# Kernel tuning notes

Measured on AMD Instinct MI355X. Metric: run time of the kernel, lower is better.

The kernel has to match this reference:

```python
import jax, jax.numpy as jnp
from jax import lax
import numpy as np


D_MODEL = 1024
BATCH = 8
SEQ = 4096
DEPTH = 2

NSA_HEADS = 8
NSA_GROUPS = 2
NSA_HPG = NSA_HEADS // NSA_GROUPS
NSA_DK = 64
CMP_LEN = 32
CMP_STRIDE = 16
CMP_HID = 256
SLC_BLOCK = 64
SLC_TOPN = 16
WINDOW = 512
Q_BLOCK = 128
SGU_CHUNK = 128
SGU_GROUPS = 4
SGU_WIDTH = 512
SGU_GROUP_DIM = SGU_WIDTH // SGU_GROUPS
RWKV_HEADS = 8
RWKV_HEAD_DIM = 64
RWKV_WIDTH = RWKV_HEADS * RWKV_HEAD_DIM
DECAY_LORA = 64
AAA_LORA = 64
MV_LORA = 32
GATE_LORA = 128
N_BRANCH = 3
BRANCH_WIDTH = 512
D_FF = 2816
MACARON_WEIGHT = 0.5
RMS_EPS = 1e-6
LN_EPS = 1e-5
LNX_EPS = 64e-5
NEG_INF = -1e30
FORCE_SCORE = 1e4

NSA_SPLITS = (NSA_HEADS * NSA_DK,) + (NSA_GROUPS * NSA_DK,) * 6 + (3 * NSA_HEADS,)
RWKV_SPLITS = (RWKV_WIDTH,) * 3 + (DECAY_LORA, AAA_LORA, GATE_LORA)
RWKV_COLS = sum(RWKV_SPLITS)
IN_SPLITS = (sum(NSA_SPLITS), 2 * SGU_WIDTH, RWKV_COLS, N_BRANCH * D_MODEL)
IN_COLS = sum(IN_SPLITS)


def _split(z, sizes):
    return jnp.split(z, np.cumsum(sizes)[:-1].tolist(), axis=-1)


def rms_norm(x, g):
    xf = x.astype(jnp.float32)
    y = xf * lax.rsqrt(jnp.mean(jnp.square(xf), -1, keepdims=True) + RMS_EPS)
    return (y * g).astype(x.dtype)


def layer_norm(x, g, b):
    xf = x.astype(jnp.float32)
    mu = xf.mean(-1, keepdims=True)
    var = jnp.mean(jnp.square(xf - mu), -1, keepdims=True)
    return ((xf - mu) * lax.rsqrt(var + LN_EPS) * g + b).astype(x.dtype)


def _pre(x, g, m):
    return rms_norm(x, g) * (1 + m[:, 1][:, None]) + m[:, 0][:, None]


def _swiglu(h, w_in, w_out):
    w_gate, w_up = w_in[:, :D_FF], w_in[:, D_FF:]
    return (jax.nn.silu(h @ w_gate) * (h @ w_up)) @ w_out


def _alibi_slopes():
    h = np.arange(1, NSA_HEADS + 1, dtype=np.float32)
    return jnp.asarray(2.0 ** (-8.0 * h / NSA_HEADS), jnp.float32).reshape(NSA_GROUPS, NSA_HPG)


def _masked_softmax(s, valid):
    s = jnp.where(valid, s, NEG_INF)
    return jnp.where(valid, jax.nn.softmax(s, axis=-1), 0.0)


def _selection_map(n_cmp, n_slc):
    rs, rc = SLC_BLOCK // CMP_STRIDE, CMP_LEN // CMP_STRIDE
    j = np.arange(n_slc)[:, None, None]
    i = np.broadcast_to(rs * j - np.arange(rs)[None, :, None] - np.arange(rc)[None, None, :], (n_slc, rs, rc))
    jj = np.broadcast_to(j, i.shape)
    ok = (i >= 0) & (i < n_cmp)
    m = np.zeros((n_cmp, n_slc), np.float32)
    np.add.at(m, (i[ok], jj[ok]), 1.0)
    return jnp.asarray(m)


def _compress(blk, pe, w1, w2):
    B, n, L, G, DK = blk.shape
    blk = (blk + pe[:, None, :]).transpose(0, 1, 3, 2, 4).reshape(B, n, G, L * DK)
    return jax.nn.silu(blk @ w1) @ w2


def nsa_mixer(p, k_w1, k_w2, k_pe, v_w1, v_w2, v_pe):
    B, S, _ = p.shape
    G, HPG, DK = NSA_GROUPS, NSA_HPG, NSA_DK
    f32 = jnp.float32
    q, kc, vc, ks, vs, kw, vw, gt = _split(p, NSA_SPLITS)
    q = (q * NSA_DK ** -0.5).reshape(B, S, G, HPG, DK)
    kc, vc, ks, vs, kw, vw = [z.reshape(B, S, G, DK) for z in (kc, vc, ks, vs, kw, vw)]
    gt = jax.nn.sigmoid(gt.astype(f32)).reshape(B, S, G, HPG, 3)
    n_cmp = (S - CMP_LEN) // CMP_STRIDE + 1
    cmp_idx = np.arange(n_cmp)[:, None] * CMP_STRIDE + np.arange(CMP_LEN)[None, :]
    kc = _compress(kc[:, cmp_idx], k_pe, k_w1, k_w2)
    vc = _compress(vc[:, cmp_idx], v_pe, v_w1, v_w2)
    cmp_end = jnp.asarray(cmp_idx[:, -1], jnp.int32)
    n_slc = S // SLC_BLOCK
    n_top = min(SLC_TOPN, n_slc)
    sel_map = _selection_map(n_cmp, n_slc)
    ks = ks.reshape(B, n_slc, SLC_BLOCK, G, DK).transpose(0, 3, 1, 2, 4)
    vs = vs.reshape(B, n_slc, SLC_BLOCK, G, DK).transpose(0, 3, 1, 2, 4)
    pad = ((0, 0), (WINDOW, 0), (0, 0), (0, 0))
    kw, vw = jnp.pad(kw, pad), jnp.pad(vw, pad)
    slopes = _alibi_slopes()
    b_ix = jnp.arange(B)[:, None, None, None]
    g_ix = jnp.arange(G)[None, :, None, None]
    slc_ids = jnp.arange(n_slc, dtype=jnp.int32)
    n_qb = S // Q_BLOCK

    def to_blocks(z):
        return jnp.moveaxis(z.reshape((B, n_qb, Q_BLOCK) + z.shape[2:]), 1, 0)

    def one_block(args):
        qb, gb, s0 = args
        t = s0 + jnp.arange(Q_BLOCK, dtype=jnp.int32)
        d_c = (t[:, None] - cmp_end[None, :]).astype(f32)
        s_c = jnp.einsum('bqghd,bngd->bghqn', qb, kc, preferred_element_type=f32)
        p_c = _masked_softmax(s_c - slopes[:, :, None, None] * d_c, d_c >= 0)
        o_c = jnp.einsum('bghqn,bngd->bqghd', p_c.astype(vc.dtype), vc, preferred_element_type=f32)
        imp = jnp.einsum('bghqn,nj->bgqj', p_c, sel_map)
        cur = (t // SLC_BLOCK)[:, None]
        forced = (slc_ids == 0) | (slc_ids == cur) | (slc_ids == cur - 1)
        live = slc_ids * SLC_BLOCK <= t[:, None]
        imp = jnp.where(forced, FORCE_SCORE, jnp.where(live, imp, NEG_INF))
        _, sel = lax.top_k(imp, n_top)
        k_sel = ks[b_ix, g_ix, sel].reshape(B, G, Q_BLOCK, n_top * SLC_BLOCK, DK)
        v_sel = vs[b_ix, g_ix, sel].reshape(B, G, Q_BLOCK, n_top * SLC_BLOCK, DK)
        pos_s = (sel[..., None] * SLC_BLOCK + jnp.arange(SLC_BLOCK, dtype=jnp.int32)).reshape(B, G, Q_BLOCK, n_top * SLC_BLOCK)
        d_s = (t[:, None] - pos_s).astype(f32)[:, :, None]
        s_s = jnp.einsum('bqghd,bgqkd->bghqk', qb, k_sel, preferred_element_type=f32)
        p_s = _masked_softmax(s_s - slopes[:, :, None, None] * d_s, d_s >= 0)
        o_s = jnp.einsum('bghqk,bgqkd->bqghd', p_s.astype(v_sel.dtype), v_sel, preferred_element_type=f32)
        k_win = lax.dynamic_slice_in_dim(kw, s0, WINDOW + Q_BLOCK, axis=1)
        v_win = lax.dynamic_slice_in_dim(vw, s0, WINDOW + Q_BLOCK, axis=1)
        pos_w = s0 - WINDOW + jnp.arange(WINDOW + Q_BLOCK, dtype=jnp.int32)
        d_w = t[:, None] - pos_w[None, :]
        valid_w = (d_w >= 0) & (d_w < WINDOW) & (pos_w[None, :] >= 0)
        s_w = jnp.einsum('bqghd,bkgd->bghqk', qb, k_win, preferred_element_type=f32)
        p_w = _masked_softmax(s_w - slopes[:, :, None, None] * d_w.astype(f32), valid_w)
        o_w = jnp.einsum('bghqk,bkgd->bqghd', p_w.astype(v_win.dtype), v_win, preferred_element_type=f32)
        o = gb[..., 0:1] * o_c + gb[..., 1:2] * o_s + gb[..., 2:3] * o_w
        return o.reshape(B, Q_BLOCK, NSA_HEADS * NSA_DK).astype(p.dtype)

    starts = jnp.arange(n_qb, dtype=jnp.int32) * Q_BLOCK
    out = lax.map(one_block, (to_blocks(q), to_blocks(gt), starts))
    return jnp.moveaxis(out, 0, 1).reshape(B, S, NSA_HEADS * NSA_DK)


def sgu_mixer(p, ln_g, ln_b, w_s, b_s):
    B, S, _ = p.shape
    u, v = jnp.split(jax.nn.gelu(p), 2, axis=-1)
    v = layer_norm(v, ln_g, ln_b)
    v = v.reshape(B, S // SGU_CHUNK, SGU_CHUNK, SGU_GROUPS, SGU_GROUP_DIM)
    causal = jnp.tril(jnp.ones((SGU_CHUNK, SGU_CHUNK), dtype=bool))
    w = jnp.where(causal, w_s, 0).astype(v.dtype)
    s = jnp.einsum('gts,bnsgc->bntgc', w, v) + b_s.T[:, :, None]
    return u * s.reshape(B, S, SGU_WIDTH)


def rwkv7_mixer(p, mu, w0, w2, a0, a2, g2, k_k, k_a, r_k, lnx_g, lnx_b, v_first, v_res):
    B, S, _ = p.shape
    H, N = RWKV_HEADS, RWKV_HEAD_DIM
    f32 = jnp.float32
    p_prev = jnp.pad(p, ((0, 0), (1, 0), (0, 0)))[:, :-1]
    p = p + (p_prev - p) * mu
    r, k, v, wd, ad, gd = _split(p, RWKV_SPLITS)
    w = -jax.nn.softplus(-(w0 + jnp.tanh(wd) @ w2)) - 0.5
    a = jax.nn.sigmoid(a0 + ad @ a2)
    g = jax.nn.sigmoid(gd) @ g2
    if v_res is None:
        v_first = v
    else:
        v0, v1, v2 = v_res
        v = v + (v_first - v) * jax.nn.sigmoid(v0 + (v @ v1) @ v2)

    def heads(z):
        return z.astype(f32).reshape(B, S, H, N)

    kk = heads(k * k_k)
    kk = kk / jnp.maximum(jnp.linalg.norm(kk, axis=-1, keepdims=True), 1e-12)
    k = k * (1 + (a - 1) * k_a)
    rh, kh, vh, ah = heads(r), heads(k), heads(v), heads(a)
    decay = jnp.exp(-jnp.exp(heads(w)))
    xs = tuple(jnp.moveaxis(z, 1, 0) for z in (rh, decay, kh, vh, -kk, kk * ah))

    def step(state, inp):
        r_t, w_t, k_t, v_t, a_t, b_t = inp
        sa = jnp.einsum('bhij,bhj->bhi', state, a_t)
        state = state * w_t[:, :, None, :] + sa[..., None] * b_t[:, :, None, :] + v_t[..., None] * k_t[:, :, None, :]
        return state, jnp.einsum('bhij,bhj->bhi', state, r_t)

    _, y = lax.scan(step, jnp.zeros((B, H, N, N), f32), xs)
    y = jnp.moveaxis(y, 0, 1)
    mean = y.mean(-1, keepdims=True)
    var = jnp.mean(jnp.square(y - mean), -1, keepdims=True)
    y = ((y - mean) * lax.rsqrt(var + LNX_EPS)).reshape(B, S, RWKV_WIDTH) * lnx_g + lnx_b
    bonus = (jnp.sum(rh * kh * r_k, -1, keepdims=True) * vh).reshape(B, S, RWKV_WIDTH)
    y = (y + bonus) * g
    return y.astype(p.dtype), v_first


def setup_inputs(seed: int = 0) -> dict:
    key = jax.random.key(seed)
    ks = iter(jax.random.split(key, 40))
    L, D = DEPTH, D_MODEL

    def nrm(shape, s):
        return s * jax.random.normal(next(ks), shape, jnp.float32)

    return {
        'x': nrm((BATCH, SEQ, D), 1.0),
        'c': nrm((BATCH, D), 1.0),
        'ada_w': nrm((L, D, 9 * D), 0.5 * D ** -0.5),
        'ada_b': nrm((L, 9 * D), 0.02),
        'pre_g': 1.0 + nrm((L, 3, D), 0.1),
        'post_g': 1.0 + nrm((L, 3, D), 0.1),
        'ffn_w_in': nrm((L, 2, D, 2 * D_FF), D ** -0.5),
# ... rest of the reference not shown
```

## Files before the change

kernel.hip:

```cpp
#include <hip/hip_runtime.h>
#include <hip/hip_cooperative_groups.h>
#include <cstdio>
#include <cstdint>
namespace cg = cooperative_groups;

#ifndef COOP
#define COOP 1
#endif

typedef unsigned short u16;
using bf16x8 = __attribute__((ext_vector_type(8))) short;
using f32x4 = __attribute__((ext_vector_type(4))) float;

constexpr int T = 32768, D = 1024, SEQ = 4096, DFF = 2816;
constexpr int PS1 = 2072, PS2 = 3328;
constexpr int MIXC = 7192, MIXN = 4120;
constexpr size_t OFF_P1 = 0;
constexpr size_t OFF_P2 = OFF_P1 + (size_t)T * PS1 * 2;
constexpr size_t OFF_H = OFF_P2 + (size_t)T * PS2 * 2;
constexpr size_t OFF_WMIX = OFF_H + (size_t)T * 1024 * 2;
constexpr size_t OFF_WG = OFF_WMIX + (size_t)4224 * 1024 * 2;
constexpr size_t OFF_WB = OFF_WG + (size_t)3072 * 1024 * 2;
constexpr size_t OFF_WO = OFF_WB + (size_t)3 * 1024 * 512 * 2;
constexpr size_t OFF_W1 = OFF_WO + (size_t)1024 * 1024 * 2;
constexpr size_t OFF_WIN = OFF_W1 + (size_t)2 * 256 * 2048 * 2;
constexpr size_t OFF_WOUT = OFF_WIN + (size_t)5632 * 1024 * 2;
constexpr size_t OFF_VFIRST = OFF_WOUT + (size_t)1024 * 2816 * 2;
constexpr size_t OFF_VT = OFF_VFIRST + (size_t)T * 512 * 2;
constexpr size_t OFF_MOD = OFF_VT + (size_t)2 * 8 * 2 * 64 * 4096 * 2;
constexpr size_t OFF_PB = OFF_MOD + (size_t)2 * 8 * 9216 * 4;
constexpr size_t OFF_HID = OFF_PB + (size_t)1024 * 1792 * 2;
constexpr size_t OFF_KC = OFF_HID + (size_t)2 * 4096 * 256 * 2;
constexpr size_t OFF_VC = OFF_KC + (size_t)8 * 2 * 256 * 64 * 2;
constexpr size_t OFF_LV = OFF_VC + (size_t)8 * 2 * 64 * 256 * 2;
constexpr size_t OFF_CNT = OFF_LV + (size_t)T * 32 * 4;
constexpr size_t WS_END = OFF_CNT + 4096;
constexpr size_t OFF_ACT = OFF_P1;
constexpr size_t OFF_YF = OFF_ACT + (size_t)T * DFF * 2;
constexpr size_t OFF_H2 = OFF_P2;
constexpr size_t OFF_MERGED = OFF_P2;
constexpr size_t OFF_YM = OFF_MERGED + (size_t)T * 1024 * 2;
constexpr size_t OFF_YC = OFF_H;

constexpr int SMEM_BYTES = 73728;

struct Params { const float* in[35]; float* out; char* ws; };

__device__ __forceinline__ int tidx() { int t = __builtin_amdgcn_workitem_id_x(); asm volatile("" : "+v"(t)); return t; }
__device__ __forceinline__ void gbar(unsigned* cnt, unsigned target) {
  asm volatile("s_waitcnt vmcnt(0) lgkmcnt(0)" ::: "memory");
  __syncthreads();
  if (tidx() == 0) {
    __builtin_amdgcn_fence(__ATOMIC_RELEASE, "agent");
    asm volatile("s_waitcnt vmcnt(0)" ::: "memory");
    __hip_atomic_fetch_add(cnt, 1u, __ATOMIC_RELAXED, __HIP_MEMORY_SCOPE_AGENT);
    while (__hip_atomic_load(cnt, __ATOMIC_RELAXED, __HIP_MEMORY_SCOPE_AGENT) < target) __builtin_amdgcn_s_sleep(1);
    __builtin_amdgcn_fence(__ATOMIC_ACQUIRE, "agent");
    asm volatile("s_waitcnt vmcnt(0)" ::: "memory");
  }
  __syncthreads();
}
__device__ __forceinline__ float dpp_sum16(float v) {
  v += __int_as_float(__builtin_amdgcn_update_dpp(0, __float_as_int(v), 0xB1, 0xF, 0xF, true));
  v += __int_as_float(__builtin_amdgcn_update_dpp(0, __float_as_int(v), 0x4E, 0xF, 0xF, true));
  v += __int_as_float(__builtin_amdgcn_update_dpp(0, __float_as_int(v), 0x141, 0xF, 0xF, true));
  v += __int_as_float(__builtin_amdgcn_update_dpp(0, __float_as_int(v), 0x140, 0xF, 0xF, true));
  return v;
}
__device__ __forceinline__ float bf2f(u16 u) { return __uint_as_float(((unsigned)u) << 16); }
__device__ __forceinline__ u16 f2bf(float f) { __bf16 r = (__bf16)f; return *(u16*)&r; }
typedef __attribute__((ext_vector_type(2))) float f2_t;
typedef __attribute__((ext_vector_type(2))) __bf16 b2_t;
__device__ __forceinline__ unsigned pack2(float a, float b) { f2_t v = {a, b}; b2_t r = __builtin_convertvector(v, b2_t); return *(unsigned*)&r; }
__device__ __forceinline__ float sigmoidf_(float x) { return 1.f / (1.f + __expf(-x)); }
__device__ __forceinline__ float siluf_(float x) { return x / (1.f + __expf(-x)); }
__device__ __forceinline__ float geluf_(float x) { float u = 0.7978845608028654f * (x + 0.044715f * x * x * x); return x / (1.f + __expf(-2.f * u)); }
__device__ __forceinline__ float tanhf_(float x) { return 1.f - 2.f / (1.f + __expf(2.f * x)); }
__device__ __forceinline__ float wave_sum(float v) {
#pragma unroll
  for (int o = 32; o >= 1; o >>= 1) v += __shfl_xor(v, o);
  return v;
}
__device__ __forceinline__ f32x4 mfma16(bf16x8 a, bf16x8 b, f32x4 c) { return __builtin_amdgcn_mfma_f32_16x16x32_bf16(a, b, c, 0, 0, 0); }

__device__ __forceinline__ void conv_w(const float* src, int ld, int K, u16* dst, int NR, int nvalid, int coff, int kind, char* smem) {
  float* tl = (float*)smem;
  const int tid = tidx();
  const int ktn = K >> 6, ntile = (NR >> 6) * ktn;
  for (int tix = blockIdx.x; tix < ntile; tix += gridDim.x) {
    const int R0 = (tix / ktn) << 6, k0 = (tix % ktn) << 6;
    const int c = tid & 63, kq = tid >> 6;
    const int R = R0 + c;
    int sc; bool ok;
    if (kind == 0) { sc = coff + R; ok = R < nvalid; }
    else { int ntl = R >> 7, w = (R >> 6) & 1, n = (R >> 4) & 3, r = R & 15; sc = ((n >= 2) ? DFF : 0) + ntl * 64 + w * 32 + (n & 1) * 16 + r; ok = true; }
#pragma unroll 4
    for (int i = 0; i < 16; ++i) {
      int k = k0 + kq * 16 + i;
      tl[c * 65 + kq * 16 + i] = ok ? src[(size_t)k * ld + sc] : 0.f;
    }
    __syncthreads();
    {
      const int r = tid >> 2, ks = tid & 3;
      const float* s = tl + r * 65 + ks * 16;
      uint4 o0, o1;
      o0.x = pack2(s[0], s[1]); o0.y = pack2(s[2], s[3]); o0.z = pack2(s[4], s[5]); o0.w = pack2(s[6], s[7]);
      o1.x = pack2(s[8], s[9]); o1.y = pack2(s[10], s[11]); o1.z = pack2(s[12], s[13]); o1.w = pack2(s[14], s[15]);
      uint4* dp = (uint4*)(dst + (size_t)(R0 + r) * K + k0 + ks * 16);
      dp[0] = o0; dp[1] = o1;
    }
    __syncthreads();
  }
}

__device__ __forceinline__ void conv_ffn(const Params& p, int l, int f, char* smem) {
  conv_w(p.in[6] + (size_t)(l * 2 + f) * D * (2 * DFF), 2 * DFF, D, (u16*)(p.ws + OFF_WIN), 5632, 5632, 0, 1, smem);
  conv_w(p.in[7] + (size_t)(l * 2 + f) * DFF * D, D, DFF, (u16*)(p.ws + OFF_WOUT), 1024, 1024, 0, 0, smem);
}
__device__ __forceinline__ void conv_mix(const Params& p, int l, char* smem) {
  const float* mw = p.in[8] + (size_t)l * D * MIXC;
  conv_w(mw, MIXC, D, (u16*)(p.ws + OFF_WMIX), 4224, MIXN, 0, 0, smem);
  conv_w(mw, MIXC, D, (u16*)(p.ws + OFF_WG), 3072, 3072, MIXN, 0, smem);
  for (int i = 0; i < 3; ++i)
    conv_w(p.in[9] + (size_t)(l * 3 + i) * 512 * D, D, 512, (u16*)(p.ws + OFF_WB) + (size_t)i * 1024 * 512, 1024, 1024, 0, 0, smem);
  conv_w(p.in[10] + (size_t)l * D * D, D, D, (u16*)(p.ws + OFF_WO), 1024, 1024, 0, 0, smem);
  conv_w(p.in[11] + (size_t)l * 2048 * 256, 256, 2048, (u16*)(p.ws + OFF_W1), 256, 256, 0, 0, smem);
  conv_w(p.in[14] + (size_t)l * 2048 * 256, 256, 2048, (u16*)(p.ws + OFF_W1) + (size_t)256 * 2048, 256, 256, 0, 0, smem);
}

__device__ __forceinline__ void phase_mod(const Params& p, char* smem) {
  float* cond = (float*)smem;
  float* red = cond + 8192;
  const int tid = tidx();
  float* MOD = (float*)(p.ws + OFF_MOD);
  for (int item = blockIdx.x; item < 288; item += gridDim.x) {
    for (int e = tid; e < 8192; e += 256) cond[e] = siluf_(p.in[1][e]);
    __syncthreads();
    const int l = item / 144, n0 = (item % 144) * 64, col = n0 + (tid & 63), kq = tid >> 6;
    float acc[8];
#pragma unroll
    for (int b = 0; b < 8; ++b) acc[b] = 0.f;
    const float* w = p.in[2] + (size_t)l * D * 9216 + col;
#pragma unroll 4
    for (int k = kq * 256; k < kq * 256 + 256; ++k) {
      float wv = w[(size_t)k * 9216];
#pragma unroll
      for (int b = 0; b < 8; ++b) acc[b] += cond[b * 1024 + k] * wv;
    }
#pragma unroll
    for (int b = 0; b < 8; ++b) red[(kq * 8 + b) * 64 + (tid & 63)] = acc[b];
    __syncthreads();
    for (int e = tid; e < 512; e += 256) {
      int b = e >> 6, c = e & 63;
      float s = red[(0 * 8 + b) * 64 + c] + red[(1 * 8 + b) * 64 + c] + red[(2 * 8 + b) * 64 + c] + red[(3 * 8 + b) * 64 + c];
      MOD[(size_t)(l * 8 + b) * 9216 + n0 + c] = s + p.in[3][(size_t)l * 9216 + n0 + c];
    }
    __syncthreads();
  }
}

__device__ __forceinline__ void phase_norm(const float* xin, float* xout, const u16* y, const float* postg, const float* gate, float wgt,
                           const float* preg, const float* shift, const float* scale, u16* h) {
  const int lane = tidx() & 63, wid = tidx() >> 6;
  for (int row = blockIdx.x * 4 + wid; row < T; row += gridDim.x * 4) {
    const int b = row >> 12;
    float4 xv[4];
#pragma unroll
    for (int i = 0; i < 4; ++i) xv[i] = *(const float4*)(xin + (size_t)row * D + i * 256 + lane * 4);
    if (y) {
      float yv[4][4]; float ss = 0.f;
#pragma unroll
      for (int i = 0; i < 4; ++i) {
        uint2 u = *(const uint2*)(y + (size_t)row * D + i * 256 + lane * 4);
        yv[i][0] = bf2f((u16)(u.x & 0xffff)); yv[i][1] = bf2f((u16)(u.x >> 16));
        yv[i][2] = bf2f((u16)(u.y & 0xffff)); yv[i][3] = bf2f((u16)(u.y >> 16));
        ss += yv[i][0] * yv[i][0] + yv[i][1] * yv[i][1] + yv[i][2] * yv[i][2] + yv[i][3] * yv[i][3];
      }
      ss = wave_sum(ss);
      const float rs = rsqrtf(ss * (1.f / 1024.f) + 1e-6f) * wgt;
#pragma unroll
      for (int i = 0; i < 4; ++i) {
        const int c = i * 256 + lane * 4;
        float4 g = *(const float4*)(gate + (size_t)b * 9216 + c);
        float4 pg = *(const float4*)(postg + c);
        xv[i].x += g.x * yv[i][0] * rs * pg.x; xv[i].y += g.y * yv[i][1] * rs * pg.y;
        xv[i].z += g.z * yv[i][2] * rs * pg.z; xv[i].w += g.w * yv[i][3] * rs * pg.w;
      }
    }
    if (xout) {
#pragma unroll
      for (int i = 0; i < 4; ++i) *(float4*)(xout + (size_t)row * D + i * 256 + lane * 4) = xv[i];
    }
    if (h) {
      float ss = 0.f;
#pragma unroll
      for (int i = 0; i < 4; ++i) ss += xv[i].x * xv[i].x + xv[i].y * xv[i].y + xv[i].z * xv[i].z + xv[i].w * xv[i].w;
      ss = wave_sum(ss);
      const float rs = rsqrtf(ss * (1.f / 1024.f) + 1e-6f);
#pragma unroll
      for (int i = 0; i < 4; ++i) {
        const int c = i * 256 + lane * 4;
        float4 pg = *(const float4*)(preg + c);
        float4 sh = *(const float4*)(shift + (size_t)b * 9216 + c);
        float4 sc = *(const float4*)(scale + (size_t)b * 9216 + c);
        uint2 o;
        o.x = pack2(xv[i].x * rs * pg.x * (1.f + sc.x) + sh.x, xv[i].y * rs * pg.y * (1.f + sc.y) + sh.y);
        o.y = pack2(xv[i].z * rs * pg.z * (1.f + sc.z) + sh.z, xv[i].w * rs * pg.w * (1.f + sc.w) + sh.w);
        *(uint2*)(h + (size_t)row * D + c) = o;
      }
    }
// ... 448 lines not shown
          s += t4.x * v1[c * 32 + j] + t4.y * v1[(c + 1) * 32 + j] + t4.z * v1[(c + 2) * 32 + j] + t4.w * v1[(c + 3) * 32 + j];
        }
        lv[r * 32 + j] = s;
      }
      __syncthreads();
    }
    {
      float aw[2][16], aa[2][16], am[2][16];
#pragma unroll
      for (int c = 0; c < 2; ++c)
#pragma unroll
        for (int r = 0; r < 16; ++r) { aw[c][r] = 0.f; aa[c][r] = 0.f; am[c][r] = 0.f; }
#pragma unroll 2
      for (int i = 0; i < 64; i += 4) {
        float wv[2][4], av[2][4];
#pragma unroll
        for (int c = 0; c < 2; ++c)
#pragma unroll
          for (int u = 0; u < 4; ++u) { wv[c][u] = w2[(i + u) * 512 + tid + c * 256]; av[c][u] = a2[(i + u) * 512 + tid + c * 256]; }
#pragma unroll
        for (int r = 0; r < 16; ++r) {
          const float4 tw = *(const float4*)(twd + r * 64 + i);
          const float4 ta = *(const float4*)(adl + r * 64 + i);
#pragma unroll
          for (int c = 0; c < 2; ++c) {
            aw[c][r] += tw.x * wv[c][0] + tw.y * wv[c][1] + tw.z * wv[c][2] + tw.w * wv[c][3];
            aa[c][r] += ta.x * av[c][0] + ta.y * av[c][1] + ta.z * av[c][2] + ta.w * av[c][3];
          }
        }
      }
      if (l > 0) {
        const float* v2 = p.in[34];
#pragma unroll 2
        for (int j = 0; j < 32; j += 4) {
          float vv[2][4];
#pragma unroll
          for (int c = 0; c < 2; ++c)
#pragma unroll
            for (int u = 0; u < 4; ++u) vv[c][u] = v2[(j + u) * 512 + tid + c * 256];
#pragma unroll
          for (int r = 0; r < 16; ++r) {
            const float4 t4 = *(const float4*)(lv + r * 32 + j);
#pragma unroll
            for (int c = 0; c < 2; ++c) am[c][r] += t4.x * vv[c][0] + t4.y * vv[c][1] + t4.z * vv[c][2] + t4.w * vv[c][3];
          }
        }
      }
#pragma unroll
      for (int c = 0; c < 2; ++c) {
        const int ch = tid + c * 256;
        const float w0v = w0[ch], a0v = a0[ch], kkv = kkp[ch], kav = kap[ch];
        const float v0v = (l > 0) ? p.in[32][ch] : 0.f;
        float kval[16];
#pragma unroll
        for (int r = 0; r < 16; ++r) kval[r] = bf2f(P2[(size_t)(tok0 + r) * PS2 + 512 + ch]);
#pragma unroll
        for (int r = 0; r < 16; ++r) {
          u16* row = P2 + (size_t)(tok0 + r) * PS2;
          const float wpre = w0v + aw[c][r];
          const float nx = -wpre;
          const float sp = fmaxf(nx, 0.f) + __logf(1.f + __expf(-fabsf(nx)));
          const float w = -sp - 0.5f;
          const float decay = __expf(-__expf(w));
          const float a = sigmoidf_(a0v + aa[c][r]);
          const float kk = kval[r] * kkv;
          const float ss = wave_sum(kk * kk);
          const float kkn = kk / fmaxf(sqrtf(ss), 1e-12f);
          row[1792 + ch] = f2bf(decay);
          row[2304 + ch] = f2bf(kkn);
          row[2816 + ch] = f2bf(kkn * a);
          row[512 + ch] = f2bf(kval[r] * (1.f + (a - 1.f) * kav));
          if (l > 0) {
            const float v = vsh[r * 512 + ch];
            const float vf = bf2f(VF[(size_t)(tok0 + r) * 512 + ch]);
            row[1024 + ch] = f2bf(v + (vf - v) * sigmoidf_(v0v + am[c][r]));
          }
        }
      }
    }
    __syncthreads();
  }
}

__device__ __forceinline__ void scan_item(const Params& p, int item, char* smem) {
  const u16* P2 = (const u16*)(p.ws + OFF_P2); u16* YC = (u16*)(p.ws + OFF_P1) + 1560;
  float* vb = (float*)smem;
  float* yb = vb + 2 * 6 * 16 * 64;
  const int tid = tidx(), lane = tid & 63, wid = tid >> 6;
  const int rq = item & 3, h = (item >> 2) & 7, b = item >> 5;
  const int rl = lane >> 4, cq = lane & 15;
  const int rloc = wid * 4 + rl;
  const int ihead = rq * 16 + rloc;
  const int j0 = cq * 4;
  const size_t tokb = (size_t)b * 4096;
  float s0 = 0.f, s1 = 0.f, s2 = 0.f, s3 = 0.f;
  uint4 pre[3];
  auto gload = [&](int c) {
#pragma unroll
    for (int i = 0; i < 3; ++i) {
      const int v = tid + i * 256; const int vec = v >> 7, rem = v & 127, step = rem >> 3, c8 = rem & 7;
      const int off = (vec == 0) ? 0 : (vec == 1) ? 1792 : (vec == 2) ? 512 : (vec == 3) ? 1024 : (vec == 4) ? 2304 : 2816;
      pre[i] = *(const uint4*)(P2 + (tokb + c * 16 + step) * PS2 + off + h * 64 + c8 * 8);
    }
  };
  auto lstore = [&](int buf) {
#pragma unroll
    for (int i = 0; i < 3; ++i) {
      const int v = tid + i * 256; const int vec = v >> 7, rem = v & 127, step = rem >> 3, c8 = rem & 7;
      float* d = vb + ((buf * 6 + vec) * 16 + step) * 64 + c8 * 8;
      float4 f0, f1;
      f0.x = bf2f((u16)(pre[i].x & 0xffff)); f0.y = bf2f((u16)(pre[i].x >> 16)); f0.z = bf2f((u16)(pre[i].y & 0xffff)); f0.w = bf2f((u16)(pre[i].y >> 16));
      f1.x = bf2f((u16)(pre[i].z & 0xffff)); f1.y = bf2f((u16)(pre[i].z >> 16)); f1.z = bf2f((u16)(pre[i].w & 0xffff)); f1.w = bf2f((u16)(pre[i].w >> 16));
      *(float4*)d = f0; *(float4*)(d + 4) = f1;
    }
  };
  gload(0); lstore(0);
  __syncthreads();
  for (int c = 0; c < 256; ++c) {
    const int buf = c & 1;
    if (c + 1 < 256) gload(c + 1);
    const float* base = vb + buf * 6 * 16 * 64;
#define SC_LOAD(X, ST) { r##X = *(const float4*)(base + (0 * 16 + (ST)) * 64 + j0); w##X = *(const float4*)(base + (1 * 16 + (ST)) * 64 + j0); \
      k##X = *(const float4*)(base + (2 * 16 + (ST)) * 64 + j0); v##X = base[(3 * 16 + (ST)) * 64 + ihead]; \
      n##X = *(const float4*)(base + (4 * 16 + (ST)) * 64 + j0); b##X = *(const float4*)(base + (5 * 16 + (ST)) * 64 + j0); }
#define SC_STEP(X, ST) { float sa = s0 * n##X.x + s1 * n##X.y + s2 * n##X.z + s3 * n##X.w; \
      sa = -dpp_sum16(sa); \
      s0 = s0 * w##X.x + sa * b##X.x + v##X * k##X.x; s1 = s1 * w##X.y + sa * b##X.y + v##X * k##X.y; \
      s2 = s2 * w##X.z + sa * b##X.z + v##X * k##X.z; s3 = s3 * w##X.w + sa * b##X.w + v##X * k##X.w; \
      float y = s0 * r##X.x + s1 * r##X.y + s2 * r##X.z + s3 * r##X.w; \
      y = dpp_sum16(y); yb[(ST) * 16 + rloc] = y; }
    {
      float4 rA, wA, kA, nA, bA, rB, wB, kB, nB, bB; float vA, vB;
      SC_LOAD(A, 0)
#pragma unroll
      for (int st = 0; st < 16; st += 2) {
        SC_LOAD(B, st + 1)
        SC_STEP(A, st)
        if (st + 2 < 16) SC_LOAD(A, st + 2)
        SC_STEP(B, st + 1)
      }
    }
#undef SC_LOAD
#undef SC_STEP
    __syncthreads();
    {
      const int st = tid >> 4, r = tid & 15;
      YC[(tokb + c * 16 + st) * PS1 + h * 64 + rq * 16 + r] = f2bf(yb[st * 16 + r]);
    }
    if (c + 1 < 256) lstore(buf ^ 1);
    __syncthreads();
  }
}

__device__ __forceinline__ void phase_post(const Params& p, int l, char* smem) {
  const u16* P2 = (const u16*)(p.ws + OFF_P2); u16* YC = (u16*)(p.ws + OFF_P1) + 1560;
  float* sg = (float*)smem;
  const int tid = tidx();
  const float* g2 = p.in[26] + (size_t)l * 128 * 512;
  const float* rk = p.in[29] + (size_t)l * 512; const float* lg = p.in[30] + (size_t)l * 512; const float* lb = p.in[31] + (size_t)l * 512;
  for (int item = blockIdx.x; item < 2048; item += gridDim.x) {
    const int tok0 = item * 16;
    for (int e = tid; e < 2048; e += 256) { const int r = e >> 7, c = e & 127; sg[e] = bf2f(P2[(size_t)(tok0 + r) * PS2 + 1664 + c]); }
    __syncthreads();
    {
      float ag[2][16];
#pragma unroll
// ... 233 lines not shown
      const unsigned long long bal = __ballot((rank < 16) && live);
      if (tq == tqq) selm = bal;
      un |= bal;
    }
    __syncthreads();
    attn_reset(S);
    {
      const u16* vtb = VT + (size_t)((0 * 8 + b) * 2 + g) * 64 * 4096;
#pragma unroll 1
      for (int j = 0; j <= cur; ++j) {
        if (!((un >> j) & 1ull)) continue;
        const bool sb = (selm >> j) & 1ull;
        const u16* kb_ = P1 + (size_t)(b * 4096 + j * 64) * PS1 + 768 + g * 64;
        if (j < cur) attn_tile<1, true>(S, kb_, PS1, vtb + j * 64, 4096, j * 64, qf, slope, t, sb, c16, q4);
        else attn_tile<1, false>(S, kb_, PS1, vtb + j * 64, 4096, j * 64, qf, slope, t, sb, c16, q4);
      }
    }
    attn_fold(S, oacc, gp, 1, invl, lane);
    attn_reset(S);
    {
      const u16* vtb = VT + (size_t)((1 * 8 + b) * 2 + g) * 64 * 4096;
      int j0 = t0 - 511; if (j0 < 0) j0 = 0; j0 >>= 6;
#pragma unroll 1
      for (int j = j0; j <= cur; ++j) {
        const u16* kb_ = P1 + (size_t)(b * 4096 + j * 64) * PS1 + 896 + g * 64;
        const bool full = (j < cur) && (j * 64 >= t0 + 7 - 511);
        if (full) attn_tile<2, true>(S, kb_, PS1, vtb + j * 64, 4096, j * 64, qf, slope, t, true, c16, q4);
        else attn_tile<2, false>(S, kb_, PS1, vtb + j * 64, 4096, j * 64, qf, slope, t, true, c16, q4);
      }
    }
    attn_fold(S, oacc, gp, 2, invl, lane);
#pragma unroll
    for (int nq = 0; nq < 2; ++nq) {
      const int hh = nq * 2 + (c16 >> 3);
      u16* rp = P1 + (size_t)(tok0 + tq) * PS1 + (g * 4 + hh) * 64;
#pragma unroll
      for (int md = 0; md < 4; ++md) {
        const float* a = oacc + ((md * 2 + nq) * 4) * 64 + lane;
        uint2 o; o.x = pack2(a[0], a[64]); o.y = pack2(a[128], a[192]);
        *(uint2*)(rp + md * 16 + q4 * 4) = o;
      }
    }
  }
}

__device__ __forceinline__ const float* modp(const Params& p, int l, int sub, int kind) {
  return (const float*)(p.ws + OFF_MOD) + (size_t)l * 8 * 9216 + sub * 3072 + kind * 1024;
}

__device__ __forceinline__ void run_phase(const Params& p, int ph, char* smem) {
  char* ws = p.ws;
  if (ph == 0) {
    if (blockIdx.x == 0) { unsigned* c = (unsigned*)(ws + OFF_CNT); for (int e = tidx(); e < 1024; e += 256) c[e] = 0u; }
    phase_mod(p, smem);
  }
  int l = 0, s = -1;
  if (ph >= 2) { l = (ph - 2) / 14; s = (ph - 2) % 14; }
  const float* preg = p.in[4] + (size_t)l * 3 * 1024; const float* postg = p.in[5] + (size_t)l * 3 * 1024;
  const bool is_norm = (ph == 1) || s == 2 || s == 10 || s == 13;
  if (is_norm) {
    const float* xin = p.out; float* xout = p.out; const u16* y = nullptr; const float* pg = nullptr; const float* gate = nullptr; float wgt = 0.f;
    const float* prg = nullptr; const float* sh = nullptr; const float* sc = nullptr; u16* h = (u16*)(ws + OFF_H);
    if (ph == 1) { xin = p.in[0]; prg = p.in[4]; sh = modp(p, 0, 0, 0); sc = modp(p, 0, 0, 1); }
    else if (s == 2) { y = (const u16*)(ws + OFF_YF); pg = postg; gate = modp(p, l, 0, 2); wgt = 0.5f; prg = preg + 1024; sh = modp(p, l, 1, 0); sc = modp(p, l, 1, 1); }
    else if (s == 10) { y = (const u16*)(ws + OFF_YM); pg = postg + 1024; gate = modp(p, l, 1, 2); wgt = 1.0f; prg = preg + 2048; sh = modp(p, l, 2, 0); sc = modp(p, l, 2, 1); }
    else { y = (const u16*)(ws + OFF_YF); pg = postg + 2048; gate = modp(p, l, 2, 2); wgt = 0.5f;
      if (l == 0) { prg = p.in[4] + 3 * 1024; sh = modp(p, 1, 0, 0); sc = modp(p, 1, 0, 1); } else { h = nullptr; } }
    phase_norm(xin, xout, y, pg, gate, wgt, prg, sh, sc, h);
  }
  {
    int cl = -1, cf = 0;
    if (ph == 0) { cl = 0; cf = 0; } else if (s == 2) { cl = l; cf = 1; } else if (s == 13 && l == 0) { cl = 1; cf = 0; }
    if (cl >= 0) conv_ffn(p, cl, cf, smem);
    if (cl >= 0 && cf == 0) conv_mix(p, cl, smem);
  }
  if (s == 0 || s == 11) phase_ffn_in(p, smem);
  if (s == 1 || s == 12 || s == 9) {
    const bool o = (s == 9);
    phase_gemm_plain((const u16*)(ws + (o ? OFF_MERGED : OFF_ACT)), o ? 1024 : DFF, (const u16*)(ws + (o ? OFF_WO : OFF_WOUT)), o ? 1024 : DFF,
                     (u16*)(ws + (o ? OFF_YM : OFF_YF)), smem);
  }
  if (s == 3) phase_inproj(p, smem);
  if (s == 4) { phase_prep1(p, l); phase_sgu(p, l, smem); phase_cmp1(p, l, smem); }
  if (s == 5) { phase_prep2(p, l, smem); phase_cmp2(p, l); }
  if (s == 6) {
    const int nb = gridDim.x;
    const int sid = (nb >= 512) ? (((int)blockIdx.x & 1) ? -1 : ((int)blockIdx.x >> 1)) : (int)blockIdx.x;
    const int sstride = (nb >= 512) ? (nb >> 1) : nb;
    if (sid >= 0) {
      __builtin_amdgcn_s_setprio(3);
      for (int it = sid; it < 256; it += sstride) scan_item(p, it, smem);
      __builtin_amdgcn_s_setprio(0);
    }
    phase_nsa(p, smem, (unsigned*)(ws + OFF_CNT) + 64 + l * 64);
  }
  if (s == 7) phase_post(p, l, smem);
  if (s == 8) phase_merge(p, smem);
}

constexpr int NPHASE = 30;

#if COOP
typedef const float* __attribute__((address_space(4))) const* kargp_t;
template <int PH>
__device__ __forceinline__ void run_seq(char* smem, cg::grid_group& grid) {
  if constexpr (PH < NPHASE) {
    {
      kargp_t ka = (kargp_t)__builtin_amdgcn_kernarg_segment_ptr();
      asm volatile("" : "+s"(ka));
      Params q;
#pragma unroll
      for (int i = 0; i < 35; ++i) q.in[i] = ka[i];
      q.out = (float*)ka[35];
      q.ws = (char*)ka[36];
      run_phase(q, PH, smem);
    }
    if constexpr (PH == 0) grid.sync();
    else if constexpr (PH + 1 < NPHASE) {
      kargp_t kb = (kargp_t)__builtin_amdgcn_kernarg_segment_ptr();
      asm volatile("" : "+s"(kb));
      gbar((unsigned*)((char*)kb[36] + OFF_CNT), (unsigned)PH * gridDim.x);
    }
    run_seq<PH + 1>(smem, grid);
  }
}

__global__ void __launch_bounds__(256, 2) mega(Params p) {
  __shared__ __attribute__((aligned(16))) char smem[SMEM_BYTES];
  cg::grid_group grid = cg::this_grid();
  run_seq<0>(smem, grid);
}
#endif

template <int PH>
__global__ void __launch_bounds__(256, 2) kph(Params p) {
  __shared__ __attribute__((aligned(16))) char smem[SMEM_BYTES];
  run_phase(p, PH, smem);
}

template <int PH>
static void launch_seq(const Params& p, int grid, hipStream_t stream) {
  if constexpr (PH < NPHASE) {
    kph<PH><<<grid, 256, 0, stream>>>(p);
    launch_seq<PH + 1>(p, grid, stream);
  }
}

extern "C" void kernel_launch(void* const* d_in, const int* in_sizes, int n_in, void* d_out, int out_size, void* d_ws, size_t ws_size,
                              hipStream_t stream) {
  static int grid_blocks = 0;
  if (!grid_blocks) {
    int dev = 0, cus = 0, per_cu = 0;
    hipGetDevice(&dev);
    hipDeviceGetAttribute(&cus, hipDeviceAttributeMultiprocessorCount, dev);
    #if COOP
    hipOccupancyMaxActiveBlocksPerMultiprocessor(&per_cu, mega, 256, 0);
#else
    per_cu = 2;
#endif
    if (per_cu > 2) per_cu = 2;
    if (per_cu < 1) per_cu = 1;
    grid_blocks = cus * per_cu;
  }
  Params p{};
  for (int i = 0; i < 35; ++i) p.in[i] = (const float*)d_in[i];
  p.out = (float*)d_out;
  p.ws = (char*)d_ws;
#if COOP
  void* args[] = {&p};
  hipError_t e = hipLaunchCooperativeKernel((void*)mega, dim3(grid_blocks), dim3(256), args, 0, stream);
  if (e != hipSuccess) fprintf(stderr, "cooperative launch failed: %s (grid %d)\n", hipGetErrorString(e), grid_blocks);
#else
  launch_seq<0>(p, grid_blocks, stream);
#endif
}
```

Measured before the change: 9.742 ms.

## Use MFMA for RWKV LoRA projections in prep2 and post phases

Pre-converts the RWKV decay, a, gate and value-residual LoRA up-projection weights to bf16 in the workspace, and adds new prep2 and post phases. These compute the small LoRA matmuls with 16x16x32 bf16 MFMA over 16-token tiles instead of the previous scalar path, with reductions done by cross-lane shuffles. The aim is to cut the FMA cost and scalar weight reads of those elementwise-heavy phases. The cost is extra weight-conversion work in conv_mix and bf16 rounding of the LoRA weights and intermediates.

```diff
diff --git a/kernel.hip b/kernel.hip
--- a/kernel.hip
+++ b/kernel.hip
@@ -34,7 +34,9 @@
 constexpr size_t OFF_VC = OFF_KC + (size_t)8 * 2 * 256 * 64 * 2;
 constexpr size_t OFF_LV = OFF_VC + (size_t)8 * 2 * 64 * 256 * 2;
 constexpr size_t OFF_CNT = OFF_LV + (size_t)T * 32 * 4;
-constexpr size_t WS_END = OFF_CNT + 4096;
+constexpr size_t OFF_WL = OFF_CNT + 4096;
+constexpr int WL_W2 = 0, WL_A2 = 512 * 64, WL_G2 = 2 * 512 * 64, WL_V1 = WL_G2 + 512 * 128, WL_V2 = WL_V1 + 64 * 512, WL_END = WL_V2 + 512 * 64;
+constexpr size_t WS_END = OFF_WL + (size_t)WL_END * 2;
 constexpr size_t OFF_ACT = OFF_P1;
 constexpr size_t OFF_YF = OFF_ACT + (size_t)T * DFF * 2;
 constexpr size_t OFF_H2 = OFF_P2;
@@ -83,7 +85,7 @@
 }
 __device__ __forceinline__ f32x4 mfma16(bf16x8 a, bf16x8 b, f32x4 c) { return __builtin_amdgcn_mfma_f32_16x16x32_bf16(a, b, c, 0, 0, 0); }
 
-__device__ __forceinline__ void conv_w(const float* src, int ld, int K, u16* dst, int NR, int nvalid, int coff, int kind, char* smem) {
+__device__ __forceinline__ void conv_w(const float* src, int ld, int K, u16* dst, int NR, int nvalid, int coff, int kind, char* smem, int kvalid = 1 << 30) {
   float* tl = (float*)smem;
   const int tid = tidx();
   const int ktn = K >> 6, ntile = (NR >> 6) * ktn;
@@ -97,7 +99,7 @@
 #pragma unroll 4
     for (int i = 0; i < 16; ++i) {
       int k = k0 + kq * 16 + i;
-      tl[c * 65 + kq * 16 + i] = ok ? src[(size_t)k * ld + sc] : 0.f;
+      tl[c * 65 + kq * 16 + i] = (ok && k < kvalid) ? src[(size_t)k * ld + sc] : 0.f;
     }
     __syncthreads();
     {
@@ -126,6 +128,14 @@
   conv_w(p.in[10] + (size_t)l * D * D, D, D, (u16*)(p.ws + OFF_WO), 1024, 1024, 0, 0, smem);
   conv_w(p.in[11] + (size_t)l * 2048 * 256, 256, 2048, (u16*)(p.ws + OFF_W1), 256, 256, 0, 0, smem);
   conv_w(p.in[14] + (size_t)l * 2048 * 256, 256, 2048, (u16*)(p.ws + OFF_W1) + (size_t)256 * 2048, 256, 256, 0, 0, smem);
+  u16* WL = (u16*)(p.ws + OFF_WL);
+  conv_w(p.in[23] + (size_t)l * 64 * 512, 512, 64, WL + WL_W2, 512, 512, 0, 0, smem);
+  conv_w(p.in[25] + (size_t)l * 64 * 512, 512, 64, WL + WL_A2, 512, 512, 0, 0, smem);
+  conv_w(p.in[26] + (size_t)l * 128 * 512, 512, 128, WL + WL_G2, 512, 512, 0, 0, smem);
+  if (l > 0) {
+    conv_w(p.in[33], 32, 512, WL + WL_V1, 64, 32, 0, 0, smem);
+    conv_w(p.in[34], 512, 64, WL + WL_V2, 512, 512, 0, 0, smem, 32);
+  }
 }
 
 __device__ __forceinline__ void phase_mod(const Params& p, char* smem) {
@@ -740,6 +750,196 @@
   }
 }
 
+__device__ __forceinline__ void unpack4(uint2 u, float (&f)[4]) {
+  f[0] = bf2f((u16)(u.x & 0xffff)); f[1] = bf2f((u16)(u.x >> 16)); f[2] = bf2f((u16)(u.y & 0xffff)); f[3] = bf2f((u16)(u.y >> 16));
+}
+__device__ __forceinline__ float quad_sum(float v) { v += __shfl_xor(v, 16); v += __shfl_xor(v, 32); return v; }
+
+__device__ __forceinline__ void phase_prep2m(const Params& p, int l, char* smem) {
+  u16* P2 = (u16*)(p.ws + OFF_P2); const u16* VF = (const u16*)(p.ws + OFF_VFIRST); const u16* WL = (const u16*)(p.ws + OFF_WL);
+  u16* twl = (u16*)smem;
+  u16* adl = twl + 16 * 72;
+  u16* vl = adl + 16 * 72;
+  const int tid = tidx(), lane = tid & 63, w = tid >> 6, fr = lane & 15, fq = lane >> 4;
+  const float* w0 = p.in[22] + (size_t)l * 512; const float* a0 = p.in[24] + (size_t)l * 512;
+  const float* kkp = p.in[27] + (size_t)l * 512; const float* kap = p.in[28] + (size_t)l * 512;
+#pragma unroll 1
+  for (int item = blockIdx.x; item < 2048; item += gridDim.x) {
+    const int tok0 = item * 16;
+    {
+      const int r = tid >> 4, c = tid & 15;
+      const uint4 v = *(const uint4*)(P2 + (size_t)(tok0 + r) * PS2 + 1536 + c * 8);
+      if (c < 8) *(uint4*)(twl + r * 72 + c * 8) = v; else *(uint4*)(adl + r * 72 + (c - 8) * 8) = v;
+    }
+    if (l > 0) {
+#pragma unroll
+      for (int i = 0; i < 4; ++i) {
+        const int idx = tid + 256 * i, r = idx >> 6, c = idx & 63;
+        *(uint4*)(vl + r * 520 + c * 8) = *(const uint4*)(P2 + (size_t)(tok0 + r) * PS2 + 1024 + c * 8);
+      }
+    }
+    __syncthreads();
+    bf16x8 xw[2], xa[2];
+#pragma unroll
+    for (int ks = 0; ks < 2; ++ks) { xw[ks] = *(const bf16x8*)(twl + fr * 72 + ks * 32 + fq * 8); xa[ks] = *(const bf16x8*)(adl + fr * 72 + ks * 32 + fq * 8); }
+    bf16x8 plv = {0, 0, 0, 0, 0, 0, 0, 0};
+    if (l > 0) {
+      f32x4 lv0 = {0.f, 0.f, 0.f, 0.f}, lv1 = {0.f, 0.f, 0.f, 0.f};
+#pragma unroll 4
+      for (int ks = 0; ks < 16; ++ks) {
+        const bf16x8 xb = *(const bf16x8*)(vl + fr * 520 + ks * 32 + fq * 8);
+        const bf16x8 a0f = *(const bf16x8*)(WL + WL_V1 + (size_t)fr * 512 + ks * 32 + fq * 8);
+        const bf16x8 a1f = *(const bf16x8*)(WL + WL_V1 + (size_t)(16 + fr) * 512 + ks * 32 + fq * 8);
+        lv0 = mfma16(a0f, xb, lv0); lv1 = mfma16(a1f, xb, lv1);
+      }
+      uint4 u; u.x = pack2(lv0[0], lv0[1]); u.y = pack2(lv0[2], lv0[3]); u.z = pack2(lv1[0], lv1[1]); u.w = pack2(lv1[2], lv1[3]);
+      plv = *(bf16x8*)&u;
+    }
+    const size_t tok = (size_t)tok0 + fr;
+    u16* row = P2 + tok * PS2;
+#pragma unroll 1
+    for (int hh = 0; hh < 2; ++hh) {
+      f32x4 aw[4], aa[4], am[4];
+#pragma unroll
+      for (int m4 = 0; m4 < 4; ++m4) {
+        const int chr = w * 128 + (hh * 4 + m4) * 16 + fr;
+        f32x4 cw = {0.f, 0.f, 0.f, 0.f}, ca = {0.f, 0.f, 0.f, 0.f}, cm = {0.f, 0.f, 0.f, 0.f};
+#pragma unroll
+        for (int ks = 0; ks < 2; ++ks) {
+          cw = mfma16(*(const bf16x8*)(WL + WL_W2 + (size_t)chr * 64 + ks * 32 + fq * 8), xw[ks], cw);
+          ca = mfma16(*(const bf16x8*)(WL + WL_A2 + (size_t)chr * 64 + ks * 32 + fq * 8), xa[ks], ca);
+        }
+        if (l > 0) {
+          const uint2 g0 = *(const uint2*)(WL + WL_V2 + (size_t)chr * 64 + 4 * fq);
+          const uint2 g1 = *(const uint2*)(WL + WL_V2 + (size_t)chr * 64 + 16 + 4 * fq);
+          uint4 u; u.x = g0.x; u.y = g0.y; u.z = g1.x; u.w = g1.y;
+          cm = mfma16(*(bf16x8*)&u, plv, cm);
+        }
+        aw[m4] = cw; aa[m4] = ca; am[m4] = cm;
+      }
+      float kv[4][4], av[4][4], kk[4][4];
+      float ss = 0.f;
+#pragma unroll
+      for (int m4 = 0; m4 < 4; ++m4) {
+        const int ch0 = w * 128 + (hh * 4 + m4) * 16 + 4 * fq;
+        unpack4(*(const uint2*)(row + 512 + ch0), kv[m4]);
+        const float4 a0v = *(const float4*)(a0 + ch0), kkv = *(const float4*)(kkp + ch0);
+        const float a0a[4] = {a0v.x, a0v.y, a0v.z, a0v.w}, kka[4] = {kkv.x, kkv.y, kkv.z, kkv.w};
+#pragma unroll
+        for (int j = 0; j < 4; ++j) {
+          av[m4][j] = sigmoidf_(a0a[j] + aa[m4][j]);
+          kk[m4][j] = kv[m4][j] * kka[j];
+          ss += kk[m4][j] * kk[m4][j];
+        }
+      }
+      ss = quad_sum(ss);
+      const float rn = 1.f / fmaxf(sqrtf(ss), 1e-12f);
+#pragma unroll
+      for (int m4 = 0; m4 < 4; ++m4) {
+        const int ch0 = w * 128 + (hh * 4 + m4) * 16 + 4 * fq;
+        const float4 w0v = *(const float4*)(w0 + ch0), kav = *(const float4*)(kap + ch0);
+        const float w0a[4] = {w0v.x, w0v.y, w0v.z, w0v.w}, kaa[4] = {kav.x, kav.y, kav.z, kav.w};
+        float dc[4], kn[4], bb[4], kp[4];
+#pragma unroll
+        for (int j = 0; j < 4; ++j) {
+          const float nx = -(w0a[j] + aw[m4][j]);
+          const float sp = fmaxf(nx, 0.f) + __logf(1.f + __expf(-fabsf(nx)));
+          dc[j] = __expf(-__expf(-sp - 0.5f));
+          kn[j] = kk[m4][j] * rn;
+          bb[j] = kn[j] * av[m4][j];
+          kp[j] = kv[m4][j] * (1.f + (av[m4][j] - 1.f) * kaa[j]);
+        }
+        uint2 o;
+        o.x = pack2(dc[0], dc[1]); o.y = pack2(dc[2], dc[3]); *(uint2*)(row + 1792 + ch0) = o;
+        o.x = pack2(kn[0], kn[1]); o.y = pack2(kn[2], kn[3]); *(uint2*)(row + 2304 + ch0) = o;
+        o.x = pack2(bb[0], bb[1]); o.y = pack2(bb[2], bb[3]); *(uint2*)(row + 2816 + ch0) = o;
+        o.x = pack2(kp[0], kp[1]); o.y = pack2(kp[2], kp[3]); *(uint2*)(row + 512 + ch0) = o;
+        if (l > 0) {
+          float vv[4], vf[4];
+          unpack4(*(const uint2*)(vl + fr * 520 + ch0), vv);
+          unpack4(*(const uint2*)(VF + tok * 512 + ch0), vf);
+          const float4 v0v = *(const float4*)(p.in[32] + ch0);
+          const float v0a[4] = {v0v.x, v0v.y, v0v.z, v0v.w};
+          float vo[4];
+#pragma unroll
+          for (int j = 0; j < 4; ++j) vo[j] = vv[j] + (vf[j] - vv[j]) * sigmoidf_(v0a[j] + am[m4][j]);
+          o.x = pack2(vo[0], vo[1]); o.y = pack2(vo[2], vo[3]); *(uint2*)(row + 1024 + ch0) = o;
+        }
+      }
+    }
+    __syncthreads();
+  }
+}
+
+__device__ __forceinline__ void phase_postm(const Params& p, int l, char* smem) {
+  const u16* P2 = (const u16*)(p.ws + OFF_P2); u16* YC = (u16*)(p.ws + OFF_P1) + 1560; const u16* WL = (const u16*)(p.ws + OFF_WL);
+  u16* sgl = (u16*)smem;
+  const int tid = tidx(), lane = tid & 63, w = tid >> 6, fr = lane & 15, fq = lane >> 4;
+  const float* rk = p.in[29] + (size_t)l * 512; const float* lg = p.in[30] + (size_t)l * 512; const float* lb = p.in[31] + (size_t)l * 512;
+#pragma unroll 1
+  for (int item = blockIdx.x; item < 2048; item += gridDim.x) {
+    const int tok0 = item * 16;
+    {
+      const int r = tid >> 4, c = tid & 15;
+      *(uint4*)(sgl + r * 136 + c * 8) = *(const uint4*)(P2 + (size_t)(tok0 + r) * PS2 + 1664 + c * 8);
+    }
+    __syncthreads();
+    bf16x8 xb[4];
+#pragma unroll
+    for (int ks = 0; ks < 4; ++ks) xb[ks] = *(const bf16x8*)(sgl + fr * 136 + ks * 32 + fq * 8);
+    const size_t tok = (size_t)tok0 + fr;
+    const u16* row = P2 + tok * PS2;
+    u16* yrow = YC + tok * PS1;
+#pragma unroll 1
+    for (int hh = 0; hh < 2; ++hh) {
+      f32x4 ag[4];
+#pragma unroll
+      for (int m4 = 0; m4 < 4; ++m4) {
+        const int chr = w * 128 + (hh * 4 + m4) * 16 + fr;
+        f32x4 c = {0.f, 0.f, 0.f, 0.f};
+#pragma unroll
+        for (int ks = 0; ks < 4; ++ks) c = mfma16(*(const bf16x8*)(WL + WL_G2 + (size_t)chr * 128 + ks * 32 + fq * 8), xb[ks], c);
+        ag[m4] = c;
+      }
+      float yv[4][4], vv[4][4];
+      float s1 = 0.f, sb = 0.f;
+#pragma unroll
+      for (int m4 = 0; m4 < 4; ++m4) {
+        const int ch0 = w * 128 + (hh * 4 + m4) * 16 + 4 * fq;
+        float rr[4], kk[4];
+        unpack4(*(const uint2*)(yrow + ch0), yv[m4]);
+        unpack4(*(const uint2*)(row + ch0), rr);
+        unpack4(*(const uint2*)(row + 512 + ch0), kk);
+        unpack4(*(const uint2*)(row + 1024 + ch0), vv[m4]);
+        const float4 rkv = *(const float4*)(rk + ch0);
+        s1 += yv[m4][0] + yv[m4][1] + yv[m4][2] + yv[m4][3];
+        sb += rr[0] * kk[0] * rkv.x + rr[1] * kk[1] * rkv.y + rr[2] * kk[2] * rkv.z + rr[3] * kk[3] * rkv.w;
+      }
+      s1 = quad_sum(s1); sb = quad_sum(sb);
+      const float mean = s1 * (1.f / 64.f);
+      float s2 = 0.f;
+#pragma unroll
+      for (int m4 = 0; m4 < 4; ++m4)
+#pragma unroll
+        for (int j = 0; j < 4; ++j) { const float d = yv[m4][j] - mean; s2 += d * d; }
+      s2 = quad_sum(s2);
+      const float rs = rsqrtf(s2 * (1.f / 64.f) + 64e-5f);
+#pragma unroll
+      for (int m4 = 0; m4 < 4; ++m4) {
+        const int ch0 = w * 128 + (hh * 4 + m4) * 16 + 4 * fq;
+        const float4 lgv = *(const float4*)(lg + ch0), lbv = *(const float4*)(lb + ch0);
+        const float lga[4] = {lgv.x, lgv.y, lgv.z, lgv.w}, lba[4] = {lbv.x, lbv.y, lbv.z, lbv.w};
+        float o4[4];
+#pragma unroll
+        for (int j = 0; j < 4; ++j) o4[j] = ((yv[m4][j] - mean) * rs * lga[j] + lba[j] + sb * vv[m4][j]) * ag[m4][j];
+        uint2 o; o.x = pack2(o4[0], o4[1]); o.y = pack2(o4[2], o4[3]);
+        *(uint2*)(yrow + ch0) = o;
+      }
+    }
+    __syncthreads();
+  }
+}
+
 __device__ __forceinline__ void scan_item(const Params& p, int item, char* smem) {
   const u16* P2 = (const u16*)(p.ws + OFF_P2); u16* YC = (u16*)(p.ws + OFF_P1) + 1560;
   float* vb = (float*)smem;
@@ -1139,7 +1339,7 @@
   }
   if (s == 3) phase_inproj(p, smem);
   if (s == 4) { phase_prep1(p, l); phase_sgu(p, l, smem); phase_cmp1(p, l, smem); }
-  if (s == 5) { phase_prep2(p, l, smem); phase_cmp2(p, l); }
+  if (s == 5) { phase_prep2m(p, l, smem); phase_cmp2(p, l); }
   if (s == 6) {
     const int nb = gridDim.x;
     const int sid = (nb >= 512) ? (((int)blockIdx.x & 1) ? -1 : ((int)blockIdx.x >> 1)) : (int)blockIdx.x;
@@ -1151,7 +1351,7 @@
     }
     phase_nsa(p, smem, (unsigned*)(ws + OFF_CNT) + 64 + l * 64);
   }
-  if (s == 7) phase_post(p, l, smem);
+  if (s == 7) phase_postm(p, l, smem);
   if (s == 8) phase_merge(p, smem);
 }
 
```

New measurement: 9.336 ms. -4.2%, faster.
